# Kernel tuning notes

Hardware: AMD Instinct MI355X
Metric: run time of the kernel (lower is better)

The kernel has to match this reference:

```python
import math
import jax, jax.numpy as jnp
from jax import lax

D_MODEL = 2048
BATCH = 4
SEQ = 4096
DEPTH = 2

GRID_W = 64
CTX_LEN = 256
ATTN_WIDTH = D_MODEL // 2
DA_HEAD_DIM = 128
DA_HEADS = ATTN_WIDTH // (2 * DA_HEAD_DIM)
SSM_WIDTH = D_MODEL // 4
SSM_GROUP = 16
SSM_GROUPS = SSM_WIDTH // SSM_GROUP
SSM_STATE = 64
FOURIER_WIDTH = D_MODEL - ATTN_WIDTH - SSM_WIDTH
FOURIER_HEADS = 4
FOURIER_GROUP = FOURIER_WIDTH // FOURIER_HEADS
MIX_WIDTH = ATTN_WIDTH + SSM_WIDTH + FOURIER_WIDTH
IN_WIDTH = 3 * ATTN_WIDTH + SSM_WIDTH + FOURIER_WIDTH
D_FF = -(-8 * D_MODEL // (3 * 256)) * 256
N_MOD = 6
Q_BLOCK = 128
ROPE_BASE = 10000.0
ROPE_PAIRS = DA_HEAD_DIM // 4
NORM_EPS = 1e-6
SUBLN_EPS = 1e-5
DT_MIN = 1e-3
DT_MAX = 1e-1
C_SCALE = 0.5


def rmsnorm(x, g, eps=NORM_EPS):
    xf = x.astype(jnp.float32)
    y = xf * lax.rsqrt(jnp.mean(xf * xf, axis=-1, keepdims=True) + eps)
    return (y * g.astype(jnp.float32)).astype(x.dtype)


def rope_tables(n_tokens):
    rows = n_tokens // GRID_W
    r = jnp.broadcast_to(jnp.arange(rows, dtype=jnp.float32)[:, None], (rows, GRID_W)).reshape(-1)
    col = jnp.broadcast_to(jnp.arange(GRID_W, dtype=jnp.float32)[None, :], (rows, GRID_W)).reshape(-1)
    inv = ROPE_BASE ** (-jnp.arange(ROPE_PAIRS, dtype=jnp.float32) / ROPE_PAIRS)
    ang = jnp.stack([r[:, None] * inv, col[:, None] * inv], axis=1)
    return jnp.cos(ang), jnp.sin(ang)


def apply_rope2d(x, cos, sin):
    b, t, h, m, d = x.shape
    xf = x.astype(jnp.float32).reshape(b, t, h, m, 2, 2, ROPE_PAIRS)
    x1, x2 = xf[..., 0, :], xf[..., 1, :]
    cs = cos[None, :, None, None]
    sn = sin[None, :, None, None]
    out = jnp.stack([x1 * cs - x2 * sn, x2 * cs + x1 * sn], axis=-2)
    return out.reshape(b, t, h, m, d).astype(x.dtype)


def diff_attend(q, k, v, lam):
    s = jnp.einsum('bqhcd,bkhcd->bhcqk', q, k).astype(jnp.float32) * (DA_HEAD_DIM ** -0.5)
    p = jax.nn.softmax(s, axis=-1)
    a = p[:, :, 0] - lam * p[:, :, 1]
    return jnp.einsum('bhqk,bkhe->bqhe', a.astype(v.dtype), v)


def diff_attention(q, k, v, qc, kc, vc, lam_q1, lam_k1, lam_q2, lam_k2, g_subln, lam_init, cos, sin, need_ctx):
    f32 = jnp.float32
    b, t = q.shape[:2]
    lam = (jnp.exp(jnp.sum(lam_q1.astype(f32) * lam_k1.astype(f32)))
           - jnp.exp(jnp.sum(lam_q2.astype(f32) * lam_k2.astype(f32))) + lam_init)
    q = apply_rope2d(q, cos, sin)
    k = apply_rope2d(k, cos, sin)
    k_all = jnp.concatenate([kc, k], axis=1)
    v_all = jnp.concatenate([vc, v], axis=1)
    nq = t // Q_BLOCK
    qb = q.reshape(b, nq, Q_BLOCK, DA_HEADS, 2, DA_HEAD_DIM).swapaxes(0, 1)
    o = lax.map(lambda blk: diff_attend(blk, k_all, v_all, lam), qb)
    o = o.swapaxes(0, 1).reshape(b, t, DA_HEADS, 2 * DA_HEAD_DIM)

    def finish(o_):
        return (rmsnorm(o_, g_subln, SUBLN_EPS) * (1.0 - lam_init)).reshape(o_.shape[0], o_.shape[1], ATTN_WIDTH)

    out = finish(o)
    out_c = finish(diff_attend(qc, kc, vc, lam)) if need_ctx else None
    return out, out_c


def _scan_combine(left, right):
    a1, b1 = left
    a2, b2 = right
    return a1 * a2, a2 * b1 + b2


def linear_recurrence(a_bar, bu, reverse):
    a_full = jnp.broadcast_to(a_bar, bu.shape)
    return lax.associative_scan(_scan_combine, (a_full, bu), reverse=reverse, axis=1)[1]


def s5_bidirectional(u, uc, a_re, a_im, log_dt, b_re, b_im, c_re, c_im, d_skip, w_glu, b_glu, need_ctx):
    f32 = jnp.float32
    bsz, t = u.shape[:2]
    ug = u.astype(f32).reshape(bsz, t, SSM_GROUPS, SSM_GROUP)
    ucg = uc.astype(f32).reshape(bsz, uc.shape[1], SSM_GROUPS, SSM_GROUP)
    dsk = d_skip.astype(f32).reshape(SSM_GROUPS, SSM_GROUP)
    y = dsk * ug
    yc = dsk * ucg if need_ctx else None
    u_cplx = ug.astype(jnp.complex64)
    uc_cplx = ucg.astype(jnp.complex64)
    for direction in range(2):
        rev = direction == 1
        lam_a = lax.complex(a_re[direction].astype(f32), a_im[direction].astype(f32))
        dt = jnp.exp(log_dt[direction].astype(f32))[:, None]
        a_bar = jnp.exp(lam_a * dt)
        b_bar = ((a_bar - 1.0) / lam_a)[:, :, None] * lax.complex(b_re[direction].astype(f32), b_im[direction].astype(f32))
        c_mat = lax.complex(c_re[direction].astype(f32), c_im[direction].astype(f32))
        h_ctx = linear_recurrence(a_bar, jnp.einsum('btgh,gph->btgp', uc_cplx, b_bar), rev)
        h0 = h_ctx[:, 0] if rev else h_ctx[:, -1]
        bu = jnp.einsum('btgh,gph->btgp', u_cplx, b_bar)
        edge = -1 if rev else 0
        bu = bu.at[:, edge].add(a_bar * h0)
        h = linear_recurrence(a_bar, bu, rev)
        y = y + jnp.real(jnp.einsum('btgp,ghp->btgh', h, c_mat))
        if need_ctx:
            yc = yc + jnp.real(jnp.einsum('btgp,ghp->btgh', h_ctx, c_mat))

    def glu(yy):
        g = jax.nn.gelu(yy.reshape(yy.shape[0], yy.shape[1], SSM_WIDTH))
        return g * jax.nn.sigmoid(g @ w_glu.astype(f32) + b_glu.astype(f32))

    out = glu(y).astype(u.dtype)
    out_c = glu(yc).astype(uc.dtype) if need_ctx else None
    return out, out_c


def fourier_mix(u, w_four, b_four):
    bsz, t = u.shape[:2]
    ug = u.astype(jnp.float32).reshape(bsz, t, FOURIER_HEADS, FOURIER_GROUP)
    mixed = jnp.real(jnp.fft.fft2(ug, axes=(1, 3), norm='ortho')).astype(u.dtype)
    out = jnp.einsum('btgc,gcd->btgd', mixed, w_four) + b_four
    return out.reshape(bsz, t, FOURIER_WIDTH)


def split_in(z):
    b, t = z.shape[:2]
    q = z[..., :ATTN_WIDTH].reshape(b, t, DA_HEADS, 2, DA_HEAD_DIM)
    k = z[..., ATTN_WIDTH:2 * ATTN_WIDTH].reshape(b, t, DA_HEADS, 2, DA_HEAD_DIM)
    v = z[..., 2 * ATTN_WIDTH:3 * ATTN_WIDTH].reshape(b, t, DA_HEADS, 2 * DA_HEAD_DIM)
    u_ssm = z[..., 3 * ATTN_WIDTH:3 * ATTN_WIDTH + SSM_WIDTH]
    u_four = z[..., 3 * ATTN_WIDTH + SSM_WIDTH:]
    return q, k, v, u_ssm, u_four


def swiglu(h, w_gate, w_up, w_down):
    return (jax.nn.silu(h @ w_gate) * (h @ w_up)) @ w_down


def setup_inputs(seed: int = 0) -> dict:
    key = jax.random.key(seed)
    ks = jax.random.split(key, 32)
    f32 = jnp.float32
    L, D, G, P, H = DEPTH, D_MODEL, SSM_GROUPS, SSM_STATE, SSM_GROUP

    def nrm(k, shape, scale):
        return jax.random.normal(k, shape, f32) * scale

    n_idx = jnp.arange(P, dtype=f32)
    return {
        'x': nrm(ks[0], (BATCH, SEQ, D), 1.0),
        'c': nrm(ks[1], (BATCH, D), 1.0),
        'ctx': nrm(ks[2], (BATCH, CTX_LEN, D), 1.0),
        'c_ctx': nrm(ks[3], (D,), 1.0),
        'w_mod': nrm(ks[4], (L, D, N_MOD * D), D ** -0.5),
        'b_mod': nrm(ks[5], (L, N_MOD * D), 0.01),
        'g_mix_pre': 1.0 + nrm(ks[6], (L, D), 0.02),
        'g_mix_post': 1.0 + nrm(ks[7], (L, D), 0.02),
        'g_ffn_pre': 1.0 + nrm(ks[8], (L, D), 0.02),
        'g_ffn_post': 1.0 + nrm(ks[9], (L, D), 0.02),
        'w_in': nrm(ks[10], (L, D, IN_WIDTH), D ** -0.5),
        'w_out': nrm(ks[11], (L, MIX_WIDTH, D), MIX_WIDTH ** -0.5),
        'lam_q1': nrm(ks[12], (L, DA_HEAD_DIM), 0.1),
        'lam_k1': nrm(ks[13], (L, DA_HEAD_DIM), 0.1),
        'lam_q2': nrm(ks[14], (L, DA_HEAD_DIM), 0.1),
        'lam_k2': nrm(ks[15], (L, DA_HEAD_DIM), 0.1),
        'g_subln': 1.0 + nrm(ks[16], (L, 2 * DA_HEAD_DIM), 0.02),
        'ssm_a_re': -0.5 + nrm(ks[17], (L, 2, G, P), 0.01),
        'ssm_a_im': math.pi * n_idx + nrm(ks[18], (L, 2, G, P), 0.01),
        'ssm_log_dt': jax.random.uniform(ks[19], (L, 2, G), f32, minval=math.log(DT_MIN), maxval=math.log(DT_MAX)),
        'ssm_b_re': nrm(ks[20], (L, 2, G, P, H), (2 * H) ** -0.5),
        'ssm_b_im': nrm(ks[21], (L, 2, G, P, H), (2 * H) ** -0.5),
        'ssm_c_re': nrm(ks[22], (L, 2, G, H, P), C_SCALE),
        'ssm_c_im': nrm(ks[23], (L, 2, G, H, P), C_SCALE),
        'ssm_d': nrm(ks[24], (L, SSM_WIDTH), 1.0),
        'w_glu': nrm(ks[25], (L, SSM_WIDTH, SSM_WIDTH), SSM_WIDTH ** -0.5),
        'b_glu': nrm(ks[26], (L, SSM_WIDTH), 0.01),
        'w_four': nrm(ks[27], (L, FOURIER_HEADS, FOURIER_GROUP, FOURIER_GROUP), FOURIER_GROUP ** -0.5),
        'b_four': nrm(ks[28], (L, FOURIER_HEADS, FOURIER_GROUP), 0.01),
        'w_gate': nrm(ks[29], (L, D, D_FF), D ** -0.5),
        'w_up': nrm(ks[30], (L, D, D_FF), D ** -0.5),
        'w_down': nrm(ks[31], (L, D_FF, D), D_FF ** -0.5),
    }


def reference(x, c, ctx, c_ctx, w_mod, b_mod, g_mix_pre, g_mix_post, g_ffn_pre, g_ffn_post, w_in, w_out,
              lam_q1, lam_k1, lam_q2, lam_k2, g_subln, ssm_a_re, ssm_a_im, ssm_log_dt, ssm_b_re, ssm_b_im,
              ssm_c_re, ssm_c_im, ssm_d, w_glu, b_glu, w_four, b_four, w_gate, w_up, w_down):
    n_tok = x.shape[1]
    cos, sin = rope_tables(n_tok)
    xl, xc = x, ctx
    for l in range(DEPTH):
        need_ctx = l < DEPTH - 1
        lam_init = 0.8 - 0.6 * math.exp(-0.3 * l)
        m = (jax.nn.silu(c) @ w_mod[l] + b_mod[l]).reshape(c.shape[0], 1, N_MOD, D_MODEL)
        mc = (jax.nn.silu(c_ctx) @ w_mod[l] + b_mod[l]).reshape(1, 1, N_MOD, D_MODEL)

        h = rmsnorm(xl, g_mix_pre[l]) * (1.0 + m[:, :, 1]) + m[:, :, 0]
        hc = rmsnorm(xc, g_mix_pre[l]) * (1.0 + mc[:, :, 1]) + mc[:, :, 0]
        q, k, v, u_ssm, u_four = split_in(h @ w_in[l])
        qc, kc, vc, uc_ssm, uc_four = split_in(hc @ w_in[l])
        att, att_c = diff_attention(q, k, v, qc, kc, vc, lam_q1[l], lam_k1[l], lam_q2[l], lam_k2[l],
                                    g_subln[l], lam_init, cos, sin, need_ctx)
        ssm, ssm_c = s5_bidirectional(u_ssm, uc_ssm, ssm_a_re[l], ssm_a_im[l], ssm_log_dt[l], ssm_b_re[l],
                                      ssm_b_im[l], ssm_c_re[l], ssm_c_im[l], ssm_d[l], w_glu[l], b_glu[l], need_ctx)
        four = fourier_mix(u_four, w_four[l], b_four[l])
        mix = jnp.concatenate([att, ssm, four], axis=-1) @ w_out[l]
        xl = xl + m[:, :, 2] * rmsnorm(mix, g_mix_post[l])

        f = swiglu(rmsnorm(xl, g_ffn_pre[l]) * (1.0 + m[:, :, 4]) + m[:, :, 3], w_gate[l], w_up[l], w_down[l])
        xl = xl + m[:, :, 5] * rmsnorm(f, g_ffn_post[l])

        if need_ctx:
            four_c = fourier_mix(uc_four, w_four[l], b_four[l])
            mix_c = jnp.concatenate([att_c, ssm_c, four_c], axis=-1) @ w_out[l]
            xc = xc + mc[:, :, 2] * rmsnorm(mix_c, g_mix_post[l])
            fc = swiglu(rmsnorm(xc, g_ffn_pre[l]) * (1.0 + mc[:, :, 4]) + mc[:, :, 3], w_gate[l], w_up[l], w_down[l])
            xc = xc + mc[:, :, 5] * rmsnorm(fc, g_ffn_post[l])
    return xl
```

## Files before the change

### kernel.hip

```cpp
#include <hip/hip_runtime.h>
#include <hip/hip_cooperative_groups.h>
#include <cstdio>
#include <cstdint>
namespace cg = cooperative_groups;

typedef unsigned short bf16_t;
using bf16x8 = __attribute__((ext_vector_type(8))) short;
using s16x4  = __attribute__((ext_vector_type(4))) short;
using f32x4  = __attribute__((ext_vector_type(4))) float;
using f32x16 = __attribute__((ext_vector_type(16))) float;
using u32x4  = __attribute__((ext_vector_type(4))) unsigned;
using u32x2  = __attribute__((ext_vector_type(2))) unsigned;
#define LAS __attribute__((address_space(3)))

constexpr int NB = 4, SEQ = 4096, CTXL = 256, TPB = SEQ + CTXL  , TT = NB * TPB  ;
constexpr int DM = 2048, NIN = 4608, DFF = 5632, NMODC = 6 * DM  ;
constexpr int NTHREADS = 512, SHM_BYTES = 131072;

constexpr size_t al256(size_t x) { return (x + 255) / 256 * 256; }
constexpr size_t OFF_X    = 0;
constexpr size_t OFF_WIN  = OFF_X + (size_t)TT * DM * 2;
constexpr size_t OFF_WOUT = OFF_WIN + (size_t)NIN * DM * 2;
constexpr size_t OFF_WGU  = OFF_WOUT + (size_t)DM * DM * 2;
constexpr size_t OFF_WD   = OFF_WGU + (size_t)2 * DFF * DM * 2;
// ... 254 lines not shown
#pragma unroll
  for (int q = 0; q < 4; ++q) { const int s = 2 * (wu * 4 + q) + (lane >> 5), kk = (s >> 3) * 8 + ((lane & 31) >> 2), k = (kk & ~0xC) | ((kk & 4) << 1) | ((kk & 8) >> 1);
    voff[q] = k * LDV + (s & 7) * 32 + (lane & 3) * 8; }
  const int vb0 = (int)(uintptr_t)(LAS char*)V_lds + v_rd_base(lane);
  LAS char* Vl = (LAS char*)V_lds; LAS char* Kl = (LAS char*)K_lds;
#define STAGE(b, k0) do { const bf16_t* kg = Kh + (long)(k0) * LDK; const bf16_t* vg = Vh + (long)(k0) * LDV; \
    _Pragma("unroll") for (int q = 0; q < 2; ++q) __builtin_amdgcn_global_load_lds((const unsigned*)(kg + koff[q]), (LAS unsigned*)(Kl + (b) * SK + (wu * 2 + q) * 1024), 16, 0, 0); \
    _Pragma("unroll") for (int q = 0; q < 4; ++q) __builtin_amdgcn_global_load_lds((const unsigned*)(vg + voff[q]), (LAS unsigned*)(Vl + (b) * SV + (wu * 4 + q) * 1024), 16, 0, 0); } while (0)
  const int NT = seq / KVBLK;
  STAGE(0, 0);
  asm volatile("s_waitcnt vmcnt(0) lgkmcnt(0)" ::: "memory"); __builtin_amdgcn_s_barrier(); asm volatile("" ::: "memory");
  for (int j = 0; j < NT; ++j) {
    const int b = j & 1;
    f32x16 p0, p1; float mn, al; bf16x8 pa0, pa1, pa2, pa3;
    if (j + 1 < NT) STAGE(b ^ 1, (j + 1) * KVBLK);
    SBAR(); qkt(p0, p1, K_lds + b * SK, qr, r32, hi);
    partialSM(p0, p1, m_reg, mn, al);
    if (__any(al < 1.f)) { if (hi == 0) al_l[r32] = al; asm volatile("s_waitcnt lgkmcnt(0)" ::: "memory");
#pragma unroll
      for (int d = 0; d < 8; ++d)
#pragma unroll
        for (int r = 0; r < 16; ++r) o[d][r] *= al_l[crow(r, hi)]; }
    finishSM(p0, p1, al, l_reg, pa0, pa1, pa2, pa3); SBAR();
    const int vb = vb0 + b * SV;
    pv_all(o, vb, pa0, pa1, pa2, pa3);
    asm volatile("s_waitcnt vmcnt(0) lgkmcnt(0)" ::: "memory"); __builtin_amdgcn_s_barrier(); asm volatile("" ::: "memory");
  }
  if (hi == 0) li_l[r32] = l_reg; asm volatile("s_waitcnt lgkmcnt(0)" ::: "memory");
  float rli[16];
#pragma unroll
  for (int r = 0; r < 16; ++r) rli[r] = __builtin_amdgcn_rcpf(li_l[crow(r, hi)]);
  bf16_t* Ow = Ob + (long)(wid * QBLK) * LDO;
#pragma unroll
  for (int r = 0; r < 16; ++r) { int orow = crow(r, hi);
#pragma unroll
    for (int d0 = 0; d0 < 8; ++d0) Ow[(long)orow * LDO + d0 * 32 + r32] = (bf16_t)(cvtpk(o[d0][r] * rli[r], 0.f) & 0xffff); }
#undef STAGE
  __syncthreads();
}
}

struct Ctx {
  int tid, wid, lane, blk, nblk, gwave, nwave; long gtid, nthr;
};

__device__ __forceinline__ const float* modp(const Params& p, int l, int v, int j) { return (const float*)(p.ws + OFF_MOD) + ((size_t)(l * 5 + v) * NMODC + (size_t)j * DM); }

__device__ __forceinline__ void convert_weights(const Params& p, const Ctx& c, int l, float* lds) {
  constexpr int T0 = 14 * 32, T1 = 8 * 32, T2 = 44 * 32, T3 = 8 * 88, T4 = 2 * 8, TALL = T0 + T1 + T2 + T3 + T4;
  for (int it = c.blk; it < TALL; it += c.nblk) {
    int mat, ti = it;
    if (ti < T0) mat = 0; else if ((ti -= T0) < T1) mat = 1; else if ((ti -= T1) < T2) mat = 2; else if ((ti -= T2) < T3) mat = 3; else { ti -= T3; mat = 4; }
    const float* src; long ld; bf16_t* dst; long dld; int nkt;
    if (mat == 0) { src = p.w_in + (size_t)l * DM * 4096; ld = 4096; dst = (bf16_t*)(p.ws + OFF_WIN); dld = DM; nkt = 32; }
    else if (mat == 1) { src = p.w_out + (size_t)l * DM * DM; ld = DM; dst = (bf16_t*)(p.ws + OFF_WOUT); dld = DM; nkt = 32; }
    else if (mat == 2) { src = p.w_gate + (size_t)l * DM * DFF; ld = DFF; dst = (bf16_t*)(p.ws + OFF_WGU); dld = DM; nkt = 32; }
    else if (mat == 3) { src = p.w_down + (size_t)l * DFF * DM; ld = DM; dst = (bf16_t*)(p.ws + OFF_WD); dld = DFF; nkt = 88; }
    else { src = p.w_glu + (size_t)l * 512 * 512; ld = 512; dst = (bf16_t*)(p.ws + OFF_WGLU); dld = 512; nkt = 8; }
    const int n0 = (ti / nkt) * 256, k0 = (ti % nkt) * 64;
    {
      const int nn = c.tid & 255, kk0 = c.tid >> 8, np = n0 + nn; int scol = np;
      if (mat == 0) { if (np < 2048) { const int ph = np & 127; scol = (np & ~127) | (ph & 64) | (((ph >> 2) & 1) << 5) | (((ph >> 5) & 1) << 4) | (((ph >> 3) & 3) << 2) | (ph & 3); } }
      else if (mat == 2) { const int pn = np >> 8, bj = (np >> 7) & 1; scol = pn * 128 + (np & 127); if (bj) src = p.w_up + (size_t)l * DM * DFF; }
      const float* sp = src + (size_t)(k0 + kk0) * ld + scol; float v[32];
#pragma unroll
      for (int i = 0; i < 32; ++i) v[i] = sp[(size_t)(2 * i) * ld];
#pragma unroll
      for (int i = 0; i < 32; ++i) lds[(kk0 + 2 * i) * 257 + nn] = v[i];
    }
    __syncthreads();
    {
      const int kc = (c.tid & 7) * 8;
#pragma unroll
      for (int j = 0; j < 4; ++j) { const int nn = (c.tid >> 3) + 64 * j; float v[8];
#pragma unroll
        for (int i = 0; i < 8; ++i) v[i] = lds[(kc + i) * 257 + nn];
        u32x4 w = {cvtpk(v[0], v[1]), cvtpk(v[2], v[3]), cvtpk(v[4], v[5]), cvtpk(v[6], v[7])};
        *(u32x4*)(dst + (size_t)(n0 + nn) * dld + k0 + kc) = w; }
    }
    __syncthreads();
  }
}

__device__ __forceinline__ void fold_four(const Params& p, const Ctx& c, int l, float* lds) {
  float* WlT = lds;
  float* Wc = lds + 128 * 68;
  const float* wcs = (const float*)(p.ws + OFF_WCS) + (size_t)l * 2 * 4 * 128 * 128;
  bf16_t* dstb = (bf16_t*)(p.ws + OFF_WIN);
  for (int u = c.blk; u < 256; u += c.nblk) {
    const int kt = u & 31, cs = (u >> 5) & 1, g = u >> 6, k0 = kt * 64;
    const float* src = p.w_in + (size_t)l * DM * 4096 + 3584 + g * 128;
    for (int i = c.tid; i < 64 * 128; i += NTHREADS) { const int kk = i >> 7, cc = i & 127; WlT[cc * 68 + kk] = src[(size_t)(k0 + kk) * 4096 + cc]; }
    const float* wsrc = wcs + (size_t)(cs * 4 + g) * 128 * 128;
    for (int i = c.tid; i < 128 * 128; i += NTHREADS) Wc[i] = wsrc[i];
    __syncthreads();
    const int kq = c.tid & 15, dq = c.tid >> 4;
    f32x4 acc[4] = {};
    for (int cc = 0; cc < 128; ++cc) {
      const f32x4 a = *(const f32x4*)(WlT + cc * 68 + kq * 4), w = *(const f32x4*)(Wc + cc * 128 + dq * 4);
#pragma unroll
      for (int di = 0; di < 4; ++di) acc[di] += a * w[di];
    }
#pragma unroll
    for (int di = 0; di < 4; ++di) { u32x2 o = {cvtpk(acc[di][0], acc[di][1]), cvtpk(acc[di][2], acc[di][3])};
      *(u32x2*)(dstb + (size_t)(3584 + cs * 512 + g * 128 + dq * 4 + di) * DM + k0 + kq * 4) = o; }
    __syncthreads();
  }
}


__device__ __forceinline__ void ssm_tables(const Params& p, const Ctx& c) {
  float2* PW = (float2*)(p.ws + OFF_PW); float2* BB = (float2*)(p.ws + OFF_BB);
  for (long i = c.gtid; i < 2L * 32 * 2 * 64; i += c.nthr) { const int pp = (int)(i & 63), idx = (int)(i >> 6);
    const int d = idx & 1, g = (idx >> 1) & 31, l = idx >> 6, iidx = (l * 2 + d) * 32 + g;
    const float lre = p.ssm_a_re[iidx * 64 + pp], lim = p.ssm_a_im[iidx * 64 + pp], dt = expf(p.ssm_log_dt[iidx]);
    float ar = 1.f, ai = 0.f;
    for (int j = 0; j <= 32; ++j) { const float mag = expf(lre * dt * (float)j); float sn, cs; my_sincos(lim * dt * (float)j, sn, cs);
      PW[((size_t)idx * 33 + j) * 64 + pp] = make_float2(mag * cs, mag * sn); if (j == 1) { ar = mag * cs; ai = mag * sn; } }
    const float nr = ar - 1.f, ni = ai, den = 1.f / (lre * lre + lim * lim), cr = (nr * lre + ni * lim) * den, ci = (ni * lre - nr * lim) * den;
    const float* br = p.ssm_b_re + ((size_t)iidx * 64 + pp) * 16; const float* bi = p.ssm_b_im + ((size_t)iidx * 64 + pp) * 16;
    for (int h = 0; h < 16; ++h) BB[((size_t)idx * 64 + pp) * 16 + h] = make_float2(cr * br[h] - ci * bi[h], cr * bi[h] + ci * br[h]); }
}
__device__ __forceinline__ void ssm_build_mef(const Params& p, const Ctx& c, int l) {
  const float2* PW = (const float2*)(p.ws + OFF_PW) + (size_t)l * 32 * 2 * 33 * 64; const float2* BB = (const float2*)(p.ws + OFF_BB) + (size_t)l * 32 * 2 * 64 * 16;
  float* MK = (float*)(p.ws + OFF_MK) + (size_t)l * 32 * 2 * 32 * 256; bf16_t* EM = (bf16_t*)(p.ws + OFF_EM); bf16_t* TF = (bf16_t*)(p.ws + OFF_TF);
  for (long i = c.gtid; i < 32L * 2 * 32 * 256; i += c.nthr) { const int hp = (int)(i & 15), h = (int)((i >> 4) & 15), j = (int)((i >> 8) & 31), gd = (int)(i >> 13), d = gd & 1, g = gd >> 1;
    const size_t ci = ((size_t)((l * 2 + d) * 32 + g) * 16 + h) * 64; const float2* pw = PW + ((size_t)gd * 33 + j) * 64; const float2* bb = BB + (size_t)gd * 64 * 16 + hp; float a = 0.f;
    for (int pp = 0; pp < 64; ++pp) { const float cr = p.ssm_c_re[ci + pp], cim = p.ssm_c_im[ci + pp]; const float2 b = bb[pp * 16], w = pw[pp];
      const float wr = cr * b.x - cim * b.y, wi = cr * b.y + cim * b.x; a += wr * w.x - wi * w.y; }
    MK[i] = a; }
  for (long i = c.gtid; i < 32L * 256 * 32 * 2; i += c.nthr) { const int hh = (int)(i & 1), s = (int)((i >> 1) & 31), n = (int)((i >> 6) & 255), g = (int)(i >> 14), ri = n & 1, pp = (n >> 1) & 63, d = n >> 7;
    const int gd = g * 2 + d, e = d ? s : 31 - s; const float2 w = PW[((size_t)gd * 33 + e) * 64 + pp]; const float2* bb = BB + ((size_t)gd * 64 + pp) * 16 + hh * 8; float v[8];
#pragma unroll
    for (int k = 0; k < 8; ++k) { const float2 b = bb[k]; v[k] = ri ? (w.x * b.y + w.y * b.x) : (w.x * b.x - w.y * b.y); }
    u32x4 o = {cvtpk(v[0], v[1]), cvtpk(v[2], v[3]), cvtpk(v[4], v[5]), cvtpk(v[6], v[7])}; *(u32x4*)(EM + ((size_t)g * 256 + n) * 512 + s * 16 + hh * 8) = o; }
  for (long i = c.gtid; i < 32L * 512 * 2 * 16; i += c.nthr) { const int pq = (int)(i & 15), d = (int)((i >> 4) & 1), n = (int)((i >> 5) & 511), g = (int)(i >> 14), h = n & 15, t = n >> 4;
    const int gd = g * 2 + d, f = d ? 32 - t : t + 1; const size_t ci = ((size_t)((l * 2 + d) * 32 + g) * 16 + h) * 64 + pq * 4; const float2* pw = PW + ((size_t)gd * 33 + f) * 64 + pq * 4; float v[8];
#pragma unroll
    for (int k = 0; k < 4; ++k) { const float cr = p.ssm_c_re[ci + k], cim = p.ssm_c_im[ci + k]; const float2 w = pw[k]; v[2 * k] = cr * w.x - cim * w.y; v[2 * k + 1] = -(cr * w.y + cim * w.x); }
    u32x4 o = {cvtpk(v[0], v[1]), cvtpk(v[2], v[3]), cvtpk(v[4], v[5]), cvtpk(v[6], v[7])}; *(u32x4*)(TF + ((size_t)g * 512 + n) * 768 + 512 + d * 128 + pq * 8) = o; }
}
__device__ __forceinline__ void ssm_build_t(const Params& p, const Ctx& c, int l) {
  const float* MK = (const float*)(p.ws + OFF_MK) + (size_t)l * 32 * 2 * 32 * 256; bf16_t* TF = (bf16_t*)(p.ws + OFF_TF);
  for (long i = c.gtid; i < 32L * 512 * 32 * 2; i += c.nthr) { const int hh = (int)(i & 1), s = (int)((i >> 1) & 31), n = (int)((i >> 6) & 511), g = (int)(i >> 15), h = n & 15, t = n >> 4;
    const int lag = t - s; float v[8];
    if (lag != 0) { const float* m = MK + ((size_t)((g * 2 + (lag < 0 ? 1 : 0)) * 32 + (lag < 0 ? -lag : lag)) * 16 + h) * 16 + hh * 8;
#pragma unroll
      for (int k = 0; k < 8; ++k) v[k] = m[k]; }
    else { const float* m0 = MK + ((size_t)((g * 2) * 32) * 16 + h) * 16 + hh * 8; const float* m1 = MK + ((size_t)((g * 2 + 1) * 32) * 16 + h) * 16 + hh * 8; const float dsk = p.ssm_d[(size_t)l * 512 + g * 16 + h];
#pragma unroll
      for (int k = 0; k < 8; ++k) v[k] = m0[k] + m1[k] + ((hh * 8 + k) == h ? dsk : 0.f); }
    u32x4 o = {cvtpk(v[0], v[1]), cvtpk(v[2], v[3]), cvtpk(v[4], v[5]), cvtpk(v[6], v[7])}; *(u32x4*)(TF + ((size_t)g * 512 + n) * 768 + s * 16 + hh * 8) = o; }
}
__device__ __forceinline__ void ssm_carry(const Params& p, const Ctx& c, int l) {
  if (c.wid != 0) return;
  const float2* PW = (const float2*)(p.ws + OFF_PW) + (size_t)l * 32 * 2 * 33 * 64; const float* SB = (const float*)(p.ws + OFF_Z2 + Z2_SB); bf16_t* UG = (bf16_t*)(p.ws + OFF_Z2 + Z2_UG);
  for (int i = c.blk * 64 + c.lane; i < NB * 32 * 2 * 64; i += c.nblk * 64) { const int pp = i & 63, d = (i >> 6) & 1, g = (i >> 7) & 31, b = i >> 12;
    const float2 a32 = PW[((size_t)(g * 2 + d) * 33 + 32) * 64 + pp]; float hr = 0.f, hi = 0.f;
    const size_t rbase = (size_t)g * 768 + b * 136; const int col = (d * 64 + pp) * 2;
#pragma unroll 8
    for (int k = 0; k < 136; ++k) { const int ch = d == 0 ? k : (k < 8 ? 7 - k : 143 - k);
      const float2 s = *(const float2*)(SB + (rbase + ch) * 256 + col);
      *(unsigned*)(UG + (rbase + ch) * 768 + 512 + col) = cvtpk(hr, hi);
      const float nr = a32.x * hr - a32.y * hi + s.x, ni = a32.x * hi + a32.y * hr + s.y; hr = nr; hi = ni; } }
}

__device__ __forceinline__ void phase0a(const Params& p, const Ctx& c, float* lds) {
  for (int i = c.tid; i < 5 * DM; i += NTHREADS) { const float v = i < 4 * DM ? p.c[i] : p.c_ctx[i - 4 * DM]; lds[i] = v * sigmoidf_(v); }
  __syncthreads();
  {
    float* MP = (float*)(p.ws + OFF_MP);
    for (long it = c.gtid; it < 16 * 6144; it += c.nthr) {
      const int cq = (int)(it % 6144), ks = (int)(it / 6144); const int gc = cq * 4, l = gc / NMODC, col = gc % NMODC;
      const float* wp = p.w_mod + ((size_t)l * DM + (size_t)ks * 128) * NMODC + col;
      f32x4 a[5] = {};
#pragma unroll 8
      for (int k = 0; k < 128; ++k) { const f32x4 w = *(const f32x4*)(wp + (size_t)k * NMODC);
#pragma unroll
        for (int v = 0; v < 5; ++v) a[v] += w * lds[v * DM + ks * 128 + k]; }
#pragma unroll
      for (int v = 0; v < 5; ++v) *(f32x4*)(MP + ((size_t)ks * 5 + v) * 24576 + gc) = a[v];
    }
  }
  __syncthreads();
  {
    float* rc = (float*)(p.ws + OFF_ROPE); float* rs = rc + 64 * 32;
    for (long i = c.gtid; i < 64 * 32; i += c.nthr) { const int pos = (int)(i >> 5), pp = (int)(i & 31);
      const float inv = (float)exp2(-(double)pp / 32.0 * 13.287712379549449); float s, cc; my_sincos((float)pos * inv, s, cc); rc[i] = cc; rs[i] = s; }
  }
  {
    bf16_t* DB = (bf16_t*)(p.ws + OFF_DFTC);
    for (long i = c.gtid; i < 256L * 64; i += c.nthr) { const int k = (int)(i >> 6), c0 = (int)(i & 63) * 8, part = c0 >> 8, t0 = c0 & 255; float v[8];
#pragma unroll
      for (int j = 0; j < 8; ++j) { const float ph = (float)((k * (t0 + j)) & 255) * (1.f / 256.f); v[j] = (part ? __builtin_amdgcn_sinf(ph) : __builtin_amdgcn_cosf(ph)) * (1.f / 16.f); }
      u32x4 w = {cvtpk(v[0], v[1]), cvtpk(v[2], v[3]), cvtpk(v[4], v[5]), cvtpk(v[6], v[7])}; *(u32x4*)(DB + i * 8) = w; }
  }
  {
    float* W = (float*)(p.ws + OFF_WCS);
    for (long i = c.gtid; i < 2L * 2 * 4 * 128 * 128; i += c.nthr) { const int d = (int)(i & 127), cc = (int)((i >> 7) & 127), g = (int)((i >> 14) & 3), cs = (int)((i >> 16) & 1), l = (int)(i >> 17);
      const float* wf = p.w_four + ((size_t)(l * 4 + g) * 128) * 128 + d; float a = 0.f;
      for (int j = 0; j < 128; ++j) { const float ph = (float)((j * cc) & 127) * (1.f / 128.f); a += (cs ? __builtin_amdgcn_sinf(ph) : __builtin_amdgcn_cosf(ph)) * wf[(size_t)j * 128]; }
      W[i] = a * 0.08838834764831845f; }
  }
}

__device__ __forceinline__ void reduce_mod(const Params& p, const Ctx& c) {
  const float* MP = (const float*)(p.ws + OFF_MP); float* MOD = (float*)(p.ws + OFF_MOD);
  for (long o = c.gtid; o < 5L * 24576; o += c.nthr) { const int v = (int)(o / 24576), gc = (int)(o % 24576), l = gc / NMODC, col = gc % NMODC;
    float a = p.b_mod[gc];
#pragma unroll
    for (int ks = 0; ks < 16; ++ks) a += MP[((size_t)ks * 5 + v) * 24576 + gc];
    MOD[(size_t)(l * 5 + v) * NMODC + col] = a; }
}

__device__ __forceinline__ void prenorm_row(const f32x4 (&x)[8], float rinv, const float* g, const float* sc, const float* sh, bf16_t* dst, int lane) {
#pragma unroll
  for (int i = 0; i < 8; ++i) { const int col = (lane + 64 * i) * 4; const f32x4 gg = *(const f32x4*)(g + col), s1 = *(const f32x4*)(sc + col), s0 = *(const f32x4*)(sh + col);
    const f32x4 y = (x[i] * rinv * gg) * (s1 + 1.f) + s0; u32x2 o = {cvtpk(y[0], y[1]), cvtpk(y[2], y[3])}; *(u32x2*)(dst + col) = o; }
}
__device__ __forceinline__ float sumsq8(const f32x4 (&x)[8]) { float s = 0.f;
#pragma unroll
  for (int i = 0; i < 8; ++i) s += x[i][0] * x[i][0] + x[i][1] * x[i][1] + x[i][2] * x[i][2] + x[i][3] * x[i][3];
  return wave_sum(s); }

typedef _Float16 h16x4 __attribute__((ext_vector_type(4)));
__device__ __forceinline__ f32x4 ldx(const _Float16* p) { const h16x4 h = *(const h16x4*)p; return __builtin_convertvector(h, f32x4); }
__device__ __forceinline__ void stx(_Float16* p, f32x4 v) { *(h16x4*)p = __builtin_convertvector(v, h16x4); }
__device__ __forceinline__ const float* xrow_src(const Params& p, int l, int b, int t, int row) {
  const float* base = t < CTXL ? p.ctx : p.x; const size_t off = t < CTXL ? ((size_t)b * CTXL + t) * DM : ((size_t)b * SEQ + (t - CTXL)) * DM; return base + off;
}
__device__ __forceinline__ void phase_prenorm(const Params& p, const Ctx& c, int l) {
  bf16_t* Hn = (bf16_t*)(p.ws + OFF_HN);
  for (int row = c.gwave; row < TT; row += c.nwave) { const int b = row / TPB, t = row % TPB, v = t < CTXL ? 4 : b;
    f32x4 x[8]; const f32x4* xr = (const f32x4*)xrow_src(p, l, b, t, row);
#pragma unroll
    for (int i = 0; i < 8; ++i) x[i] = xr[c.lane + 64 * i];
    const float rinv = rsqrtf(sumsq8(x) * (1.f / DM) + 1e-6f);
    prenorm_row(x, rinv, p.g_mix_pre + (size_t)l * DM, modp(p, l, v, 1), modp(p, l, v, 0), Hn + (size_t)row * DM, c.lane); }
}
__device__ __forceinline__ void phase_postmix(const Params& p, const Ctx& c, int l, bool last) {
  _Float16* X = (_Float16*)(p.ws + OFF_X); const bf16_t* MIX = (const bf16_t*)(p.ws + OFF_Z1); bf16_t* Hn = (bf16_t*)(p.ws + OFF_HN);
  for (int row = c.gwave; row < TT; row += c.nwave) { const int b = row / TPB, t = row % TPB, v = t < CTXL ? 4 : b; if (last && t < CTXL) continue;
    f32x4 m[8], x[8]; const u32x2* mr = (const u32x2*)(MIX + (size_t)row * DM); _Float16* xr = X + (size_t)row * DM; const f32x4* xs = (const f32x4*)xrow_src(p, 0, b, t, row);
    if (t < CTXL) { const u32x2* sl = (const u32x2*)(p.ws + OFF_Z2) + ((size_t)b * CTXL + t) * (DM / 4);
#pragma unroll
      for (int i = 0; i < 8; ++i) { m[i] = (f32x4){0.f, 0.f, 0.f, 0.f}; x[i] = xs[c.lane + 64 * i]; }
      for (int s = 0; s < 8; ++s) {
#pragma unroll
        for (int i = 0; i < 8; ++i) { const u32x2 w = sl[(size_t)s * NB * CTXL * (DM / 4) + c.lane + 64 * i]; m[i] += (f32x4){__uint_as_float(w[0] << 16), __uint_as_float(w[0] & 0xffff0000u), __uint_as_float(w[1] << 16), __uint_as_float(w[1] & 0xffff0000u)}; } } }
    else {
#pragma unroll
    for (int i = 0; i < 8; ++i) { const u32x2 w = mr[c.lane + 64 * i]; m[i] = (f32x4){__uint_as_float(w[0] << 16), __uint_as_float(w[0] & 0xffff0000u), __uint_as_float(w[1] << 16), __uint_as_float(w[1] & 0xffff0000u)}; x[i] = (l == 0) ? xs[c.lane + 64 * i] : ldx(xr + (c.lane + 64 * i) * 4); } }
    const float r1 = rsqrtf(sumsq8(m) * (1.f / DM) + 1e-6f); const float* gp = p.g_mix_post + (size_t)l * DM; const float* m2 = modp(p, l, v, 2);
#pragma unroll
    for (int i = 0; i < 8; ++i) { const int col = (c.lane + 64 * i) * 4; x[i] += *(const f32x4*)(m2 + col) * (m[i] * r1 * *(const f32x4*)(gp + col)); stx(xr + col, x[i]); }
    const float r2 = rsqrtf(sumsq8(x) * (1.f / DM) + 1e-6f);
    prenorm_row(x, r2, p.g_ffn_pre + (size_t)l * DM, modp(p, l, v, 4), modp(p, l, v, 3), Hn + (size_t)row * DM, c.lane); }
}
__device__ __forceinline__ void phase_postffn(const Params& p, const Ctx& c, int l, bool last) {
  _Float16* X = (_Float16*)(p.ws + OFF_X); const bf16_t* F = (const bf16_t*)(p.ws + OFF_Z1 + (size_t)TT * DM * 2); bf16_t* Hn = (bf16_t*)(p.ws + OFF_HN);
  for (int row = c.gwave; row < TT; row += c.nwave) { const int b = row / TPB, t = row % TPB, v = t < CTXL ? 4 : b; if (last && t < CTXL) continue;
    f32x4 m[8], x[8]; const u32x2* mr = (const u32x2*)(F + (size_t)row * DM); _Float16* xr = X + (size_t)row * DM;
    if (t < CTXL) { const u32x2* sl = (const u32x2*)(p.ws + OFF_Z1) + ((size_t)b * CTXL + t) * (DM / 4);
#pragma unroll
      for (int i = 0; i < 8; ++i) { m[i] = (f32x4){0.f, 0.f, 0.f, 0.f}; x[i] = ldx(xr + (c.lane + 64 * i) * 4); }
      for (int s = 0; s < 11; ++s) {
#pragma unroll
        for (int i = 0; i < 8; ++i) { const u32x2 w = sl[(size_t)s * NB * CTXL * (DM / 4) + c.lane + 64 * i]; m[i] += (f32x4){__uint_as_float(w[0] << 16), __uint_as_float(w[0] & 0xffff0000u), __uint_as_float(w[1] << 16), __uint_as_float(w[1] & 0xffff0000u)}; } } }
    else {
#pragma unroll
    for (int i = 0; i < 8; ++i) { const u32x2 w = mr[c.lane + 64 * i]; m[i] = (f32x4){__uint_as_float(w[0] << 16), __uint_as_float(w[0] & 0xffff0000u), __uint_as_float(w[1] << 16), __uint_as_float(w[1] & 0xffff0000u)}; x[i] = ldx(xr + (c.lane + 64 * i) * 4); } }
    const float r1 = rsqrtf(sumsq8(m) * (1.f / DM) + 1e-6f); const float* gp = p.g_ffn_post + (size_t)l * DM; const float* m5 = modp(p, l, v, 5);
#pragma unroll
    for (int i = 0; i < 8; ++i) { const int col = (c.lane + 64 * i) * 4; x[i] += *(const f32x4*)(m5 + col) * (m[i] * r1 * *(const f32x4*)(gp + col)); }
    if (last) { f32x4* o = (f32x4*)(p.out + ((size_t)b * SEQ + (t - CTXL)) * DM);
#pragma unroll
      for (int i = 0; i < 8; ++i) o[c.lane + 64 * i] = x[i]; }
    else {
#pragma unroll
      for (int i = 0; i < 8; ++i) stx(xr + (c.lane + 64 * i) * 4, x[i]);
      const float r2 = rsqrtf(sumsq8(x) * (1.f / DM) + 1e-6f);
      prenorm_row(x, r2, p.g_mix_pre + (size_t)(l + 1) * DM, modp(p, l + 1, v, 1), modp(p, l + 1, v, 0), Hn + (size_t)row * DM, c.lane); } }
}

typedef f32x4 Acc[2][2][4][2];
__device__ __forceinline__ int lat_pm(int i) { return (i >> 4) * 17 + 1 + (i & 15); }

struct SchedMN {
  const char* A; const char* B; size_t strA, strB;
  int nM, nN, pn0, latonly, nextra, blk, nblk;
  __device__ __forceinline__ bool next(int i, gm::Unit& u) const {
    const int it = i * nblk + blk, nmain = nM * nN;
    if (it < nmain) { gm::tile_of(it, nM, nN, u.pm, u.pn); if (latonly) u.pm = lat_pm(u.pm); u.pn += pn0; return true; }
    if (it < nmain + nextra) { const int j = it - nmain; u.pm = (j / 10) * 17; u.pn = 4 + (j % 10); return true; }
    return false;
  }
  __device__ __forceinline__ const char* pA(const gm::Unit& u) const { return A + (size_t)u.pm * strA; }
  __device__ __forceinline__ const char* pB(const gm::Unit& u) const { return B + (size_t)u.pn * strB; }
};

struct EpiIn {
  bf16_t *Qb, *Kb, *Vb, *UG, *PT; const float *rc, *rs;
  __device__ __forceinline__ void operator()(const Acc& acc, const gm::Unit& u, int wr, int wc, int fr, int fq) const {
    const int pm = u.pm, pn = u.pn; const bool isctx = (pm % 17) == 0; const int brow = pm * 256;
#pragma unroll
    for (int ai = 0; ai < 2; ++ai)
#pragma unroll
      for (int m = 0; m < 4; ++m) { const int row = brow + ai * 128 + wr * 64 + m * 16 + fr;
        if (pn < 8) { bf16_t* dst = Qb + (size_t)(pn >> 2) * TT * 1024 + (size_t)row * 1024 + (pn & 3) * 256 + wc * 32 + fq * 8;
          f32x4 cs = {1.f, 1.f, 1.f, 1.f}, sn = {0.f, 0.f, 0.f, 0.f};
          if (!isctx) { const int tl = (row % TPB) - CTXL; const int pos = (wc >> 1) ? (tl & 63) : (tl >> 6); const int p0 = (wc & 1) * 16 + fq * 4;
            cs = *(const f32x4*)(rc + pos * 32 + p0); sn = *(const f32x4*)(rs + pos * 32 + p0); }
#pragma unroll
          for (int bj = 0; bj < 2; ++bj) { const f32x4 v1 = acc[ai][bj][m][0], v2 = acc[ai][bj][m][1]; const f32x4 o1 = v1 * cs - v2 * sn, o2 = v2 * cs + v1 * sn;
            u32x4 w = {cvtpk(o1[0], o1[1]), cvtpk(o1[2], o1[3]), cvtpk(o2[0], o2[1]), cvtpk(o2[2], o2[3])}; *(u32x4*)(dst + bj * 128) = w; } }
        else if (pn < 12) { bf16_t* dst = Vb + (size_t)row * 1024 + (pn - 8) * 256 + wc * 32 + fq * 8;
#pragma unroll
// ... 171 lines not shown
  __device__ __forceinline__ void operator()(const Acc& acc, const gm::Unit& u, int wr, int wc, int fr, int fq) const {
    bf16_t* dst = ACT + (size_t)u.pm * 256 * DFF + u.pn * 128 + wc * 32 + fq * 8;
#pragma unroll
    for (int ai = 0; ai < 2; ++ai)
#pragma unroll
      for (int m = 0; m < 4; ++m) { bf16_t* dr = dst + (size_t)(ai * 128 + wr * 64 + m * 16 + fr) * DFF; u32x4 w;
#pragma unroll
        for (int n = 0; n < 2; ++n) { const f32x4 g = acc[ai][0][m][n], uu = acc[ai][1][m][n];
          w[2 * n] = cvtpk(g[0] * sigmoidf_(g[0]) * uu[0], g[1] * sigmoidf_(g[1]) * uu[1]); w[2 * n + 1] = cvtpk(g[2] * sigmoidf_(g[2]) * uu[2], g[3] * sigmoidf_(g[3]) * uu[3]); }
        *(u32x4*)dr = w; }
  }
};
__device__ __forceinline__ void phase_gemm_gu(const Params& p, const Ctx& c, bool last, LAS unsigned char* lds) {
  SchedMN S; S.A = p.ws + OFF_HN; S.B = p.ws + OFF_WGU; S.strA = (size_t)256 * DM * 2; S.strB = (size_t)256 * DM * 2; S.blk = c.blk; S.nblk = c.nblk;
  S.nM = last ? 64 : 68; S.latonly = last ? 1 : 0; S.nN = 44; S.pn0 = 0; S.nextra = 0;
  EpiGU E; E.ACT = (bf16_t*)(p.ws + OFF_Z2);
  gm::gemm_phase<true, true>(lds, DM, DM, DM, S, E);
}

__device__ __forceinline__ void phase_attn(const Params& p, const Ctx& c, int l, char* lds) {
  const bf16_t* Qb = (const bf16_t*)(p.ws + OFF_Z1 + Z1_Q); const bf16_t* Kb = (const bf16_t*)(p.ws + OFF_Z1 + Z1_K); const bf16_t* Vb = (const bf16_t*)(p.ws + OFF_Z1 + Z1_V);
  bf16_t* O = (bf16_t*)(p.ws + OFF_HN);
  const int ntot = (l == 0) ? 512 + 32 : 512;
  for (int v = c.blk; v < ntot; v += c.nblk) {
    int combo, qb, seq;
    if (v < 512) { const int rd = v >> 8, w = v & 255; combo = rd * 16 + (w & 7) * 2 + ((w >> 3) >> 4); qb = 1 + ((w >> 3) & 15); seq = TPB; }
    else { combo = v - 512; qb = 0; seq = CTXL; }
    const int mp = combo & 1, h = (combo >> 1) & 3, b = combo >> 3;
    const size_t r0 = (size_t)b * TPB;
    at::body(Qb + (r0 + qb * 256) * 1024 + (h * 2 + mp) * 128, Kb + r0 * 1024 + (h * 2 + mp) * 128, Vb + r0 * 1024 + h * 256,
             O + (r0 + qb * 256) * DM + (h * 2 + mp) * 256, seq, lds);
  }
}

__device__ __forceinline__ void phase_combine(const Params& p, const Ctx& c, int l, bool last) {
  const bf16_t* O = (const bf16_t*)(p.ws + OFF_HN); bf16_t* Cat = (bf16_t*)(p.ws + OFF_Z2 + Z2_CAT);
  const float lam_init = 0.8f - 0.6f * expf(-0.3f * (float)l);
  float lam;
  { const float a1 = p.lam_q1[l * 128 + c.lane] * p.lam_k1[l * 128 + c.lane] + p.lam_q1[l * 128 + 64 + c.lane] * p.lam_k1[l * 128 + 64 + c.lane];
    const float a2 = p.lam_q2[l * 128 + c.lane] * p.lam_k2[l * 128 + c.lane] + p.lam_q2[l * 128 + 64 + c.lane] * p.lam_k2[l * 128 + 64 + c.lane];
    lam = expf(wave_sum(a1)) - expf(wave_sum(a2)) + lam_init; }
  const f32x4 gs = *(const f32x4*)(p.g_subln + (size_t)l * 256 + c.lane * 4);
  for (int row = c.gwave; row < TT; row += c.nwave) { const int t = row % TPB; if (last && t < CTXL) continue;
    const bf16_t* orow = O + (size_t)row * DM; bf16_t* crow_ = Cat + (size_t)row * DM;
#pragma unroll
    for (int h = 0; h < 4; ++h) { const u32x2 a = *(const u32x2*)(orow + (h * 2) * 256 + c.lane * 4), bq = *(const u32x2*)(orow + (h * 2 + 1) * 256 + c.lane * 4);
      f32x4 o; o[0] = __uint_as_float(a[0] << 16) - lam * __uint_as_float(bq[0] << 16); o[1] = __uint_as_float(a[0] & 0xffff0000u) - lam * __uint_as_float(bq[0] & 0xffff0000u);
      o[2] = __uint_as_float(a[1] << 16) - lam * __uint_as_float(bq[1] << 16); o[3] = __uint_as_float(a[1] & 0xffff0000u) - lam * __uint_as_float(bq[1] & 0xffff0000u);
      const float ss = wave_sum(o[0] * o[0] + o[1] * o[1] + o[2] * o[2] + o[3] * o[3]); const float r = rsqrtf(ss * (1.f / 256.f) + 1e-5f) * (1.f - lam_init);
      o = o * r * gs; u32x2 w = {cvtpk(o[0], o[1]), cvtpk(o[2], o[3])}; *(u32x2*)(crow_ + h * 256 + c.lane * 4) = w; }
  }
}


#define XB_TMO      128
#define XB_XCNT(j)  (256  + 64 * (j))
#define XB_XSUB(j)  (1280 + 64 * (j))
#define XB_XGEN(j)  (2304 + 64 * (j))
#define XB_TOP      3328
#define XB_TOPGEN   3392
#define XCD_BAR_WORDS 3456
#define XB_SPIN_CAP (1u << 18)
__device__ __forceinline__ unsigned xb_ld(unsigned* p)              { return __hip_atomic_load(p, __ATOMIC_RELAXED, __HIP_MEMORY_SCOPE_AGENT); }
__device__ __forceinline__ unsigned xb_add(unsigned* p, unsigned v) { return __hip_atomic_fetch_add(p, v, __ATOMIC_RELAXED, __HIP_MEMORY_SCOPE_AGENT); }
__device__ __forceinline__ unsigned xb_xcc_id() { return (unsigned)__builtin_amdgcn_s_getreg((3 << 11) | 20) & 0xFu; }
#define XB_SPIN(cond, bar) do { unsigned _sp = 0; while (cond) { __builtin_amdgcn_s_sleep(1); \
    if ((++_sp & 255u) == 0u) { if (xb_ld(&(bar)[XB_TMO])) break; if (_sp > XB_SPIN_CAP) { atomicAdd(&(bar)[XB_TMO], 1u); break; } } } } while (0)
struct XcdBarrier { unsigned* bar; unsigned x; volatile LAS unsigned* st; };
__device__ __forceinline__ XcdBarrier xcd_barrier_post(unsigned* bar, volatile LAS unsigned* st) {
  XcdBarrier b; b.bar = bar; b.x = xb_xcc_id(); b.st = st;
  if (threadIdx.x == 0) (void)xb_add(&bar[XB_XCNT(b.x)], 1u);
  return b;
}
__device__ __forceinline__ void xcd_barrier_complete(unsigned* bar, unsigned x, unsigned& nloc, unsigned& nx) {
  const unsigned G = gridDim.x * gridDim.y * gridDim.z;
  unsigned sum, cnt, mine, sp = 0u;
  for (;;) {
    sum = 0u; cnt = 0u; mine = 0u;
#pragma unroll
    for (unsigned j = 0; j < 16; ++j) { const unsigned c = xb_ld(&bar[XB_XCNT(j)]); sum += c; cnt += (c > 0u) ? 1u : 0u; mine = (j == x) ? c : mine; }
    if (sum == G) break;
    __builtin_amdgcn_s_sleep(1);
    if ((++sp & 255u) == 0u) { if (xb_ld(&bar[XB_TMO])) break; if (sp > XB_SPIN_CAP) { atomicAdd(&bar[XB_TMO], 1u); break; } }
  }
  nloc = mine > 0u ? mine : 1u; nx = cnt > 0u ? cnt : 1u;
}
__device__ __forceinline__ void xcd_barrier(const XcdBarrier& b) {
  asm volatile("s_waitcnt vmcnt(0)" ::: "memory");
  __syncthreads();
  if (threadIdx.x == 0) {
    unsigned* bar = b.bar;
    __builtin_amdgcn_s_waitcnt(0);
    unsigned nloc = b.st[0], nx = b.st[1];
    if (nloc == 0u) { xcd_barrier_complete(bar, b.x, nloc, nx); b.st[0] = nloc; b.st[1] = nx; }
    const unsigned old = xb_add(&bar[XB_XSUB(b.x)], 1u);
    const unsigned gen = old / nloc;
    if (old + 1u == (gen + 1u) * nloc) {
      __builtin_amdgcn_fence(__ATOMIC_RELEASE, "agent");
      asm volatile("s_waitcnt vmcnt(0)" ::: "memory");
      const unsigned og = xb_add(&bar[XB_TOP], 1u);
      const unsigned tg = og / nx;
      if (og + 1u == (tg + 1u) * nx) xb_add(&bar[XB_TOPGEN], 1u);
      else XB_SPIN(xb_ld(&bar[XB_TOPGEN]) == tg, bar);
      __builtin_amdgcn_fence(__ATOMIC_ACQUIRE, "agent");
      xb_add(&bar[XB_XGEN(b.x)], 1u);
      asm volatile("s_waitcnt vmcnt(0)" ::: "memory");
    } else {
      XB_SPIN(xb_ld(&bar[XB_XGEN(b.x)]) == gen, bar);
      __builtin_amdgcn_fence(__ATOMIC_ACQUIRE, "agent");
      asm volatile("s_waitcnt vmcnt(0)" ::: "memory");
    }
  }
  __syncthreads();
}

__global__ void __launch_bounds__(NTHREADS) mega(Params p_arg) {
  extern __shared__ __attribute__((aligned(16))) char shm[];
  __shared__ uint4 xb_words;
  cg::grid_group grid = cg::this_grid();
  typedef const __attribute__((address_space(4))) Params* KP;
  KP kp = (KP)__builtin_amdgcn_kernarg_segment_ptr();
  unsigned* bar = (unsigned*)(p_arg.ws + OFF_BAR);
  if (threadIdx.x == 0) xb_words = make_uint4(0u, 0u, 0u, 0u);
  if (p_arg.out == nullptr) grid.sync();
  if (threadIdx.x == 0) (void)xb_add(bar + XB_XCNT(xb_xcc_id()), 1u);
  __syncthreads();
  Ctx c;
#define RECTX() do { asm volatile("" : "+s"(kp)); int t_ = threadIdx.x; asm volatile("" : "+v"(t_)); int b_ = blockIdx.x; asm volatile("" : "+s"(b_)); \
    c.tid = t_; c.wid = t_ >> 6; c.lane = t_ & 63; c.blk = b_; c.nblk = gridDim.x; c.gwave = c.blk * 8 + c.wid; c.nwave = c.nblk * 8; \
    c.gtid = (long)c.blk * NTHREADS + c.tid; c.nthr = (long)c.nblk * NTHREADS; } while (0)
  RECTX();
  LAS unsigned char* gshm = (LAS unsigned char*)shm; float* fl = (float*)shm;

#define PP (*(const Params*)kp)
#define GSYNC() do { RECTX(); XcdBarrier xb_; xb_.bar = (unsigned*)(kp->ws + OFF_BAR); xb_.x = xb_xcc_id(); xb_.st = (volatile LAS unsigned*)&xb_words; xcd_barrier(xb_); } while (0)
  phase0a(PP, c, fl);
  RECTX(); ssm_tables(PP, c);
  RECTX(); convert_weights(PP, c, 0, fl);
  GSYNC();
  RECTX(); reduce_mod(PP, c);
  RECTX(); fold_four(PP, c, 0, fl);
  RECTX(); ssm_build_mef(PP, c, 0);
  GSYNC();
  RECTX(); ssm_build_t(PP, c, 0);
  RECTX(); phase_prenorm(PP, c, 0);
  GSYNC();
  for (int l = 0; l < 2; ++l) {
    const bool last = (l == 1);
    RECTX(); phase_gemm_in(PP, c, l, gshm);
    GSYNC();
    RECTX(); fourier_stage_a(PP, c, l);
    RECTX(); phase_ssm_states(PP, c, gshm);
    GSYNC();
    RECTX(); ssm_carry(PP, c, l);
    RECTX(); phase_attn(PP, c, l, shm);
    GSYNC();
    RECTX(); phase_ssm_y(PP, c, last, gshm);
    RECTX(); phase_combine(PP, c, l, last);
    GSYNC();
    RECTX(); phase_glu(PP, c, l, last, gshm);
    RECTX(); fourier_stage_b(PP, c, l, gshm);
    GSYNC();
    RECTX(); phase_gemm_f32out<DM, 8>(PP, c, last, kp->ws + OFF_Z2 + Z2_CAT, kp->ws + OFF_WOUT, kp->ws + OFF_Z1, kp->ws + OFF_Z2, gshm);
    GSYNC();
    if (!last) { RECTX(); ssm_build_mef(PP, c, 1); }
    RECTX(); phase_postmix(PP, c, l, last);
    GSYNC();
    RECTX(); phase_gemm_gu(PP, c, last, gshm);
    GSYNC();
    RECTX(); phase_gemm_f32out<DFF, 11>(PP, c, last, kp->ws + OFF_Z2, kp->ws + OFF_WD, kp->ws + OFF_Z1 + (size_t)TT * DM * 2, kp->ws + OFF_Z1, gshm);
    GSYNC();
    if (!last) { RECTX(); ssm_build_t(PP, c, 1); }
    RECTX(); phase_postffn(PP, c, l, last);
    if (!last) { RECTX(); convert_weights(PP, c, 1, fl); RECTX(); fold_four(PP, c, 1, fl); GSYNC(); }
  }
}

extern "C" void kernel_launch(void* const* d_in, const int* in_sizes, int n_in, void* d_out, int out_size, void* d_ws, size_t ws_size,
                              hipStream_t stream) {
  static int grid_blocks = 0;
  if (!grid_blocks) {
    (void)hipFuncSetAttribute((const void*)mega, hipFuncAttributeMaxDynamicSharedMemorySize, SHM_BYTES);
    int dev = 0, cus = 0, per_cu = 0;
    (void)hipGetDevice(&dev);
    (void)hipDeviceGetAttribute(&cus, hipDeviceAttributeMultiprocessorCount, dev);
    (void)hipOccupancyMaxActiveBlocksPerMultiprocessor(&per_cu, mega, NTHREADS, SHM_BYTES);
    if (per_cu < 1) per_cu = 1;
    grid_blocks = cus;
  }
  if (n_in != 32 || ws_size < WS_NEED) { fprintf(stderr, "kernel_launch: bad n_in %d or ws %zu < %zu\n", n_in, ws_size, WS_NEED); return; }
  Params p{};
  const float** f = (const float**)&p;
  for (int i = 0; i < 32; ++i) f[i] = (const float*)d_in[i];
  p.out = (float*)d_out; p.ws = (char*)d_ws;
  (void)hipMemsetAsync((char*)d_ws + OFF_BAR, 0, 16384, stream);
  void* args[] = {&p};
  hipError_t e = hipLaunchCooperativeKernel((void*)mega, dim3(grid_blocks), dim3(NTHREADS), args, SHM_BYTES, stream);
  if (e != hipSuccess) fprintf(stderr, "cooperative launch failed: %s (grid %d)\n", hipGetErrorString(e), grid_blocks);
}
```

Before: 4.965 ms.

## Parallelize SSM carry scan across all waves via chunked two-level scan

The sequential 136-step SSM carry scan previously ran on wave 0 of each block only. Now all 8 waves each scan a 17-step chunk locally, publish their chunk-end states through LDS, and combine them with a prefix using A^17 computed by repeated squaring. Each wave then corrects its local states and writes them out. This cuts the serial chain length and uses idle waves, at the cost of extra LDS traffic, two block barriers per iteration and more registers.

```diff
diff --git a/kernel.hip b/kernel.hip
--- a/kernel.hip
+++ b/kernel.hip
@@ -430,17 +430,35 @@
       for (int k = 0; k < 8; ++k) v[k] = m0[k] + m1[k] + ((hh * 8 + k) == h ? dsk : 0.f); }
     u32x4 o = {cvtpk(v[0], v[1]), cvtpk(v[2], v[3]), cvtpk(v[4], v[5]), cvtpk(v[6], v[7])}; *(u32x4*)(TF + ((size_t)g * 512 + n) * 768 + s * 16 + hh * 8) = o; }
 }
-__device__ __forceinline__ void ssm_carry(const Params& p, const Ctx& c, int l) {
-  if (c.wid != 0) return;
+__device__ __forceinline__ void ssm_carry(const Params& p, const Ctx& c, int l, float* lds) {
   const float2* PW = (const float2*)(p.ws + OFF_PW) + (size_t)l * 32 * 2 * 33 * 64; const float* SB = (const float*)(p.ws + OFF_Z2 + Z2_SB); bf16_t* UG = (bf16_t*)(p.ws + OFF_Z2 + Z2_UG);
-  for (int i = c.blk * 64 + c.lane; i < NB * 32 * 2 * 64; i += c.nblk * 64) { const int pp = i & 63, d = (i >> 6) & 1, g = (i >> 7) & 31, b = i >> 12;
-    const float2 a32 = PW[((size_t)(g * 2 + d) * 33 + 32) * 64 + pp]; float hr = 0.f, hi = 0.f;
-    const size_t rbase = (size_t)g * 768 + b * 136; const int col = (d * 64 + pp) * 2;
-#pragma unroll 8
-    for (int k = 0; k < 136; ++k) { const int ch = d == 0 ? k : (k < 8 ? 7 - k : 143 - k);
-      const float2 s = *(const float2*)(SB + (rbase + ch) * 256 + col);
-      *(unsigned*)(UG + (rbase + ch) * 768 + 512 + col) = cvtpk(hr, hi);
-      const float nr = a32.x * hr - a32.y * hi + s.x, ni = a32.x * hi + a32.y * hr + s.y; hr = nr; hi = ni; } }
+  float2* E = (float2*)lds;
+  for (int base = c.blk * 64; base < NB * 32 * 2 * 64; base += c.nblk * 64) {
+  const int i = base + c.lane; const bool act = true; const int ii = i;
+  const int pp = ii & 63, d = (ii >> 6) & 1, g = (ii >> 7) & 31, b = ii >> 12, w = c.wid;
+  const float2 a32 = PW[((size_t)(g * 2 + d) * 33 + 32) * 64 + pp];
+  const size_t rbase = (size_t)g * 768 + b * 136; const int col = (d * 64 + pp) * 2;
+  float2 s[17], hl[17];
+#pragma unroll
+  for (int kk = 0; kk < 17; ++kk) { const int k = 17 * w + kk; const int ch = d == 0 ? k : (k < 8 ? 7 - k : 143 - k); s[kk] = *(const float2*)(SB + (rbase + ch) * 256 + col); }
+  float hr = 0.f, hi = 0.f;
+#pragma unroll
+  for (int kk = 0; kk < 17; ++kk) { hl[kk] = make_float2(hr, hi); const float nr = a32.x * hr - a32.y * hi + s[kk].x, ni = a32.x * hi + a32.y * hr + s[kk].y; hr = nr; hi = ni; }
+  E[w * 64 + c.lane] = make_float2(hr, hi);
+  float ar = a32.x, ai = a32.y;
+#pragma unroll
+  for (int q = 0; q < 4; ++q) { const float t = ar * ar - ai * ai; ai = 2.f * ar * ai; ar = t; }
+  { const float t = ar * a32.x - ai * a32.y; ai = ar * a32.y + ai * a32.x; ar = t; }
+  __syncthreads();
+  float pr = 0.f, pi = 0.f;
+  for (int q = 0; q < w; ++q) { const float2 e = E[q * 64 + c.lane]; const float nr = ar * pr - ai * pi + e.x, ni = ar * pi + ai * pr + e.y; pr = nr; pi = ni; }
+  if (act) {
+#pragma unroll
+    for (int kk = 0; kk < 17; ++kk) { const int k = 17 * w + kk; const int ch = d == 0 ? k : (k < 8 ? 7 - k : 143 - k);
+      *(unsigned*)(UG + (rbase + ch) * 768 + 512 + col) = cvtpk(hl[kk].x + pr, hl[kk].y + pi);
+      const float nr = a32.x * pr - a32.y * pi, ni = a32.x * pi + a32.y * pr; pr = nr; pi = ni; } }
+  __syncthreads();
+  }
 }
 
 __device__ __forceinline__ void phase0a(const Params& p, const Ctx& c, float* lds) {
@@ -918,7 +936,7 @@
     RECTX(); fourier_stage_a(PP, c, l);
     RECTX(); phase_ssm_states(PP, c, gshm);
     GSYNC();
-    RECTX(); ssm_carry(PP, c, l);
+    RECTX(); ssm_carry(PP, c, l, fl);
     RECTX(); phase_attn(PP, c, l, shm);
     GSYNC();
     RECTX(); phase_ssm_y(PP, c, last, gshm);
```

Result: no change. 4.935 ms (-0.6%).
